# Kernel tuning notes

Measured on AMD Instinct MI355X. Metric: run time of the kernel, lower is better.

The kernel has to match this reference:

```python
"""One inference step of a hybrid decoder trunk (1 layer) for a prompt group and a sample group
sharing the same weights.

Layer (pre-RMSNorm, plain residual adds):
  xn = RMSNorm(h)
  z  = xn @ w_in  (single combined projection; columns partitioned among head groups)
      [ q (8x128) | k (8x128) | v (8x128) | g (1024) | u (1024) | vg (1024) ]
  retention head group (8 heads): rotary q/k, multi-scale decay gamma_h = 1 - 2^(-5-h),
      chunkwise-recurrent form (chunk 128), per-head RMS group norm, swish(g) gate -> 1024 ch
  chunk spatial-gating head group (8 groups x 128 ch): u*(W_s[g] vn + b[g]) inside 128-aligned chunks,
      W_s masked lower-triangular (diagonal included), vn = LayerNorm(gelu(vg)) -> 1024 ch
  h = h + concat(ret, gmlp) @ w_o
  ConvFFN: a = RMSNorm(h) @ w_up (2*D_FF), causal depthwise conv width 3 over positions,
      split -> silu(gate) * up -> @ w_down ; h = h + ffn
  per-layer embedding: h = h + (p[i] @ w_ple_proj) * sigmoid(RMSNorm(h) @ w_ple_gate)
Final RMSNorm.

Inputs:
  x_prompt (BATCH, SEQ, D_MODEL), x_sample (DEC_BATCH, DEC_SEQ, D_MODEL)
  p_prompt (DEPTH, BATCH, SEQ, 256), p_sample (DEPTH, DEC_BATCH, DEC_SEQ, 256)
  state_ret  (DEPTH, DEC_BATCH, RET_HEADS, RET_DK, RET_DV)  retention recurrent matrix state
  state_conv (DEPTH, DEC_BATCH, CONV_W-1, 2*D_FF)          last 2 up-projected rows of the ConvFFN
  weights with leading DEPTH axis, g_final (D_MODEL,)
Outputs (tuple):
  y_prompt          (BATCH, SEQ, D_MODEL)
  y_sample          (DEC_BATCH, DEC_SEQ, D_MODEL)
  ret_state_prompt  (DEPTH, BATCH, RET_HEADS, RET_DK, RET_DV)
  conv_state_prompt (DEPTH, BATCH, CONV_W-1, 2*D_FF)
  ret_state_sample  (DEPTH, DEC_BATCH, RET_HEADS, RET_DK, RET_DV)
  conv_state_sample (DEPTH, DEC_BATCH, CONV_W-1, 2*D_FF)
  gm_v_sample       (DEPTH, DEC_BATCH, DEC_SEQ, GM_WIDTH)  normalised v rows of the new chunk
"""
import math
import jax, jax.numpy as jnp
from jax import lax

D_MODEL = 2048
BATCH = 4
SEQ = 2048
DEPTH = 1
DEC_BATCH = 128
DEC_SEQ = 1
PAST_LEN = 16384

RET_HEADS = 8
RET_DK = 128
RET_DV = 128
RET_QK = RET_HEADS * RET_DK
RET_WIDTH = RET_HEADS * RET_DV
RET_CHUNK = 128
GM_GROUPS = 8
GM_GROUP_DIM = 128
GM_WIDTH = GM_GROUPS * GM_GROUP_DIM
GM_CHUNK = 128
MIX_WIDTH = RET_WIDTH + GM_WIDTH
IN_COLS = 2 * RET_QK + 2 * RET_WIDTH + 2 * GM_WIDTH
D_FF = 5632
CONV_W = 3
PLE_DIM = 256
ROPE_THETA = 10000.0
EPS = 1e-6


_SPLITS = [RET_QK, 2 * RET_QK, 2 * RET_QK + RET_WIDTH, 2 * RET_QK + 2 * RET_WIDTH,
           2 * RET_QK + 2 * RET_WIDTH + GM_WIDTH]


def _rmsnorm(x, g):
    x32 = x.astype(jnp.float32)
    y = x32 * lax.rsqrt(jnp.mean(x32 * x32, axis=-1, keepdims=True) + EPS)
    return (y * g.astype(jnp.float32)).astype(x.dtype)


def _layernorm(x, g, b):
    x32 = x.astype(jnp.float32)
    mu = jnp.mean(x32, axis=-1, keepdims=True)
    xc = x32 - mu
    y = xc * lax.rsqrt(jnp.mean(xc * xc, axis=-1, keepdims=True) + EPS)
    return (y * g.astype(jnp.float32) + b.astype(jnp.float32)).astype(x.dtype)


def _rope(x, pos):
    dh = x.shape[-1]
    half = dh // 2
    inv = ROPE_THETA ** (-jnp.arange(0, dh, 2, dtype=jnp.float32) / dh)
    ang = pos.astype(jnp.float32)[:, None] * inv[None, :]
    cos = jnp.cos(ang)[None, :, None, :]
    sin = jnp.sin(ang)[None, :, None, :]
    x1, x2 = x[..., :half], x[..., half:]
    return jnp.concatenate([x1 * cos - x2 * sin, x2 * cos + x1 * sin], axis=-1)


def _ret_chunk_len(L):
    if L % RET_CHUNK == 0:
        return RET_CHUNK
    if L < RET_CHUNK:
        return L
    return math.gcd(L, RET_CHUNK)


def _retention(q, k, v, S0):
    """Chunkwise-recurrent retention, exactly equal to S_t = gamma S_{t-1} + k_t v_t^T, o_t = q_t S_t.
    q, k: (B, L, H, DK) f32; v: (B, L, H, DV) f32; S0: (B, H, DK, DV) f32."""
    B, L, H, _ = q.shape
    c = _ret_chunk_len(L)
    n = L // c
    log_g = jnp.log1p(-jnp.exp2(-5.0 - jnp.arange(H, dtype=jnp.float32)))
    idx = jnp.arange(c, dtype=jnp.float32)
    diff = idx[:, None] - idx[None, :]
    dmask = jnp.where(diff >= 0, jnp.exp(log_g[:, None, None] * jnp.maximum(diff, 0.0)), 0.0)
    q_dec = jnp.exp(log_g[:, None] * (idx + 1.0))[..., None]
    k_dec = jnp.exp(log_g[:, None] * (c - 1.0 - idx))[..., None]
    c_dec = jnp.exp(log_g * c)[:, None, None]

    def to_chunks(t):
        return t.reshape(B, n, c, H, t.shape[-1]).transpose(1, 0, 3, 2, 4)

    def step(S, xs):
        qc, kc, vc = xs
        sc = jnp.einsum('bhid,bhjd->bhij', qc, kc) * dmask
        o = (jnp.einsum('bhij,bhje->bhie', sc, vc)
             + jnp.einsum('bhid,bhde->bhie', qc * q_dec, S))
        S = S * c_dec + jnp.einsum('bhjd,bhje->bhde', kc * k_dec, vc)
        return S, o

    S, o = lax.scan(step, S0, (to_chunks(q), to_chunks(k), to_chunks(v)))
    o = o.transpose(1, 0, 3, 2, 4).reshape(B, L, H, -1)
    return o, S


def _chunk_spatial(vn, ws, bs):
    """Per-group causal position mixing inside 128-aligned chunks.
    vn: (B, L, GM_WIDTH); ws: (G, C, C); bs: (G, C). Position within chunk = t mod C."""
    B, L, C = vn.shape
    c = L if L <= GM_CHUNK else GM_CHUNK
    Lp = -(-L // c) * c
    if Lp != L:
        vn = jnp.pad(vn, ((0, 0), (0, Lp - L), (0, 0)))
    n = Lp // c
    vr = vn.reshape(B, n, c, GM_GROUPS, GM_GROUP_DIM)
    mask = jnp.tril(jnp.ones((c, c), dtype=bool))
    wm = jnp.where(mask[None], ws[:, :c, :c], 0.0).astype(vn.dtype)
    out = jnp.einsum('gts,bnsgd->bntgd', wm, vr) + bs[:, :c].T.astype(vn.dtype)[None, None, :, :, None]
    return out.reshape(B, Lp, C)[:, :L]


def _layer(h, p, pos, S0, conv_buf, g_attn, w_in, gm_ln_g, gm_ln_b, gm_ws, gm_bs, w_o,
           g_ffn, w_up, conv_w, conv_b, w_down, g_ple, w_ple_gate, w_ple_proj):
    B, L, _ = h.shape
    dt = h.dtype
    xn = _rmsnorm(h, g_attn)
    z = xn @ w_in
    q, k, v, g, u, vg = jnp.split(z, _SPLITS, axis=-1)
    q = _rope(q.reshape(B, L, RET_HEADS, RET_DK).astype(jnp.float32), pos)
    k = _rope(k.reshape(B, L, RET_HEADS, RET_DK).astype(jnp.float32), pos) * (RET_DK ** -0.5)
    v = v.reshape(B, L, RET_HEADS, RET_DV).astype(jnp.float32)
    o, S_new = _retention(q, k, v, S0.astype(jnp.float32))
    o = o * lax.rsqrt(jnp.mean(o * o, axis=-1, keepdims=True) + EPS)
    ret_out = o.reshape(B, L, RET_WIDTH).astype(dt) * jax.nn.silu(g)
    u = jax.nn.gelu(u)
    vn = _layernorm(jax.nn.gelu(vg), gm_ln_g, gm_ln_b)
    gm_out = u * _chunk_spatial(vn, gm_ws, gm_bs)
    h = h + jnp.concatenate([ret_out, gm_out], axis=-1) @ w_o
    a = _rmsnorm(h, g_ffn) @ w_up
    a_ext = jnp.concatenate([conv_buf.astype(dt), a], axis=1)
    ac = (a_ext[:, 0:L] * conv_w[0] + a_ext[:, 1:L + 1] * conv_w[1]
          + a_ext[:, 2:L + 2] * conv_w[2] + conv_b)
    gate, up = jnp.split(ac, 2, axis=-1)
    h = h + (jax.nn.silu(gate) * up) @ w_down
    conv_new = a_ext[:, -(CONV_W - 1):]
    h = h + (p.astype(dt) @ w_ple_proj) * jax.nn.sigmoid(_rmsnorm(h, g_ple) @ w_ple_gate)
    return h, S_new, conv_new, vn


def setup_inputs(seed: int = 0) -> dict:
    key = jax.random.key(seed)
    ks = jax.random.split(key, 24)
    f32 = jnp.float32
    nrm = lambda k, shp, s: jax.random.normal(k, shp, f32) * s
    return {
        "x_prompt": nrm(ks[0], (BATCH, SEQ, D_MODEL), 1.0),
        "x_sample": nrm(ks[1], (DEC_BATCH, DEC_SEQ, D_MODEL), 1.0),
        "p_prompt": nrm(ks[2], (DEPTH, BATCH, SEQ, PLE_DIM), 1.0),
        "p_sample": nrm(ks[3], (DEPTH, DEC_BATCH, DEC_SEQ, PLE_DIM), 1.0),
        "state_ret": nrm(ks[4], (DEPTH, DEC_BATCH, RET_HEADS, RET_DK, RET_DV), 0.3),
        "state_conv": nrm(ks[5], (DEPTH, DEC_BATCH, CONV_W - 1, 2 * D_FF), 1.0),
        "g_attn": 1.0 + nrm(ks[6], (DEPTH, D_MODEL), 0.02),
        "w_in": nrm(ks[7], (DEPTH, D_MODEL, IN_COLS), D_MODEL ** -0.5),
        "gm_ln_g": 1.0 + nrm(ks[8], (DEPTH, GM_WIDTH), 0.02),
        "gm_ln_b": nrm(ks[9], (DEPTH, GM_WIDTH), 0.02),
        "gm_ws": nrm(ks[10], (DEPTH, GM_GROUPS, GM_CHUNK, GM_CHUNK), GM_CHUNK ** -0.5),
        "gm_bs": 1.0 + nrm(ks[11], (DEPTH, GM_GROUPS, GM_CHUNK), 0.02),
        "w_o": nrm(ks[12], (DEPTH, MIX_WIDTH, D_MODEL), MIX_WIDTH ** -0.5),
        "g_ffn": 1.0 + nrm(ks[13], (DEPTH, D_MODEL), 0.02),
        "w_up": nrm(ks[14], (DEPTH, D_MODEL, 2 * D_FF), D_MODEL ** -0.5),
        "conv_w": nrm(ks[15], (DEPTH, CONV_W, 2 * D_FF), CONV_W ** -0.5),
        "conv_b": nrm(ks[16], (DEPTH, 2 * D_FF), 0.02),
        "w_down": nrm(ks[17], (DEPTH, D_FF, D_MODEL), D_FF ** -0.5),
        "g_ple": 1.0 + nrm(ks[18], (DEPTH, D_MODEL), 0.02),
        "w_ple_gate": nrm(ks[19], (DEPTH, D_MODEL, D_MODEL), D_MODEL ** -0.5),
        "w_ple_proj": nrm(ks[20], (DEPTH, PLE_DIM, D_MODEL), PLE_DIM ** -0.5),
        "g_final": 1.0 + nrm(ks[21], (D_MODEL,), 0.02),
    }


def reference(x_prompt, x_sample, p_prompt, p_sample, state_ret, state_conv,
              g_attn, w_in, gm_ln_g, gm_ln_b, gm_ws, gm_bs, w_o, g_ffn, w_up, conv_w, conv_b,
              w_down, g_ple, w_ple_gate, w_ple_proj, g_final):
    Bp, Lp, _ = x_prompt.shape
    Bs, Ls, _ = x_sample.shape
    pos_p = jnp.arange(Lp, dtype=jnp.int32)
    pos_s = PAST_LEN + jnp.arange(Ls, dtype=jnp.int32)
    hp, hs = x_prompt, x_sample
    ret_p, conv_p, ret_s, conv_s, gmv_s = [], [], [], [], []
    for i in range(DEPTH):
        w = (g_attn[i], w_in[i], gm_ln_g[i], gm_ln_b[i], gm_ws[i], gm_bs[i], w_o[i],
             g_ffn[i], w_up[i], conv_w[i], conv_b[i], w_down[i], g_ple[i], w_ple_gate[i], w_ple_proj[i])
        S0p = jnp.zeros((Bp, RET_HEADS, RET_DK, RET_DV), jnp.float32)
        cb0p = jnp.zeros((Bp, CONV_W - 1, 2 * D_FF), x_prompt.dtype)
        hp, Sp, cp, _ = _layer(hp, p_prompt[i], pos_p, S0p, cb0p, *w)
        hs, Ss, cs, vs = _layer(hs, p_sample[i], pos_s, state_ret[i], state_conv[i], *w)
        ret_p.append(Sp.astype(state_ret.dtype))
        conv_p.append(cp.astype(state_conv.dtype))
        ret_s.append(Ss.astype(state_ret.dtype))
        conv_s.append(cs.astype(state_conv.dtype))
        gmv_s.append(vs)
    y_prompt = _rmsnorm(hp, g_final)
    y_sample = _rmsnorm(hs, g_final)
    return (y_prompt, y_sample, jnp.stack(ret_p), jnp.stack(conv_p),
            jnp.stack(ret_s), jnp.stack(conv_s), jnp.stack(gmv_s))
```

## Files before the change

### kernel.hip

```cpp
#include <hip/hip_runtime.h>
#include <hip/hip_cooperative_groups.h>
#include <cstdio>
#include <cstdint>
#include <cmath>
namespace cg = cooperative_groups;

#ifndef MK_N_LAUNCHES
#define MK_N_LAUNCHES 1
#endif

namespace pg8 {
#define PG8_LAS __attribute__((address_space(3)))
typedef unsigned short bf16_t;
typedef short bf16x8 __attribute__((ext_vector_type(8)));
typedef float f32x4 __attribute__((ext_vector_type(4)));
typedef unsigned u32x4 __attribute__((ext_vector_type(4)));
constexpr int BM = 256, BK = 64, HALF = 128, HTB = HALF * BK * 2  , STAGE_BYTES = 8 * HTB, NXCD = 8, WGM = 8;

__host__ __device__ __forceinline__ int lds_byte(int r, int c) { const int st = (r >> 4) * 2 + (c >> 5), rr = r & 15, cc = c & 31, ob = rr * 64 + cc * 2; return st * 1024 + (ob ^ (((ob >> 9) & 1) << 5)); }
__host__ __device__ __forceinline__ void stage_rc(int b, int& R, int& C) { const int st = b / 1024, sb = b % 1024, swz = sb ^ (((sb >> 9) & 1) << 5); R = (st >> 1) * 16 + swz / 64; C = (st & 1) * 32 + (swz % 64) / 2; }
__host__ __device__ __forceinline__ int perm32(int rho) { const int n = rho >> 4, i = rho & 15; return 8 * (i >> 2) + 4 * n + (i & 3); }

struct Unit { int pm, pn; };
struct Gemm { const bf16_t* A; const bf16_t* Bt; int M, N, K; };
// ... 347 lines not shown
                for (int m = 0; m < 4; ++m) atomic_addf(ss3 + row0 + ai * 128 + m * 16, sacc[ai][m]); }
    }
};
struct EpiUp {
    static constexpr bool PERM = false, AFTER_DRAIN = false;
    bf16* act; float* raw; const float* ss1; const float* cw; const float* cb; LAS float* wl;
    __device__ __forceinline__ void operator()(const f32x4 (&acc)[2][2][4][2], const Unit& u, int wr, int wc, int fr, int fq) const {
        const int row0 = u.pm * 256 + wr * 64 + fr;
        LAS float* wb = wl + (wr * 4 + wc) * 256;
        { const int l = fq * 16 + fr, v = l >> 3, c4 = l & 7;
          const float* src = ((v & 3) == 3 ? cb : cw + (v & 3) * NUP) + (v >> 2) * DFF + u.pn * 128 + wc * 32 + 4 * c4;
          *(LAS f32x4*)(wb + v * 32 + 4 * c4) = *(const f32x4*)src; }
        float rs[2][4];
#pragma unroll
        for (int ai = 0; ai < 2; ++ai)
#pragma unroll
            for (int m = 0; m < 4; ++m) rs[ai][m] = __builtin_amdgcn_rsqf(ss1[row0 + ai * 128 + m * 16] * (1.0f / D) + EPS);
#pragma unroll
        for (int n = 0; n < 2; ++n) {
            const int cg_ = u.pn * 128 + wc * 32 + 16 * n + 4 * fq;
            const volatile LAS f32x4* wv = (const volatile LAS f32x4*)(wb + 16 * n + 4 * fq);
#pragma unroll
            for (int ai = 0; ai < 2; ++ai) {
                f32x4 l1g = {0.f, 0.f, 0.f, 0.f}, l2g = l1g, l1u = l1g, l2u = l1g;
#pragma unroll
                for (int m = 0; m < 4; ++m) {
                    const int row = row0 + ai * 128 + m * 16;
                    f32x4 sg;
                    { const f32x4 g = acc[ai][0][m][n] * rs[ai][m];
                      if (m == 0 && fr < 2) *(f32x4*)(raw + ((size_t)(row >> 6) * 4 + 2 + fr) * NUP + cg_) = g;
                      if (m == 3 && fr >= 14) *(f32x4*)(raw + ((size_t)(row >> 6) * 4 + (fr - 14)) * NUP + cg_) = g;
                      f32x4 r1, r2, x1, x2;
#pragma unroll
                      for (int j = 0; j < 4; ++j) { r1[j] = dppf<0x121>(g[j]); r2[j] = dppf<0x122>(g[j]); }
#pragma unroll
                      for (int j = 0; j < 4; ++j) { x1[j] = fr == 0 ? l1g[j] : r1[j]; x2[j] = fr < 2 ? l2g[j] : r2[j]; }
                      l1g = r1; l2g = r2;
                      const f32x4 w0 = wv[0], w1 = wv[8], w2 = wv[16], bb = wv[24];
                      const f32x4 ag = w0 * x2 + w1 * x1 + w2 * g + bb;
#pragma unroll
                      for (int j = 0; j < 4; ++j) sg[j] = silu_(ag[j]);
                      asm volatile("" : "+v"(sg)); }
                    f32x4 o;
                    { const f32x4 up = acc[ai][1][m][n] * rs[ai][m];
                      if (m == 0 && fr < 2) *(f32x4*)(raw + ((size_t)(row >> 6) * 4 + 2 + fr) * NUP + DFF + cg_) = up;
                      if (m == 3 && fr >= 14) *(f32x4*)(raw + ((size_t)(row >> 6) * 4 + (fr - 14)) * NUP + DFF + cg_) = up;
                      f32x4 r1, r2, x1, x2;
#pragma unroll
                      for (int j = 0; j < 4; ++j) { r1[j] = dppf<0x121>(up[j]); r2[j] = dppf<0x122>(up[j]); }
#pragma unroll
                      for (int j = 0; j < 4; ++j) { x1[j] = fr == 0 ? l1u[j] : r1[j]; x2[j] = fr < 2 ? l2u[j] : r2[j]; }
                      l1u = r1; l2u = r2;
                      const f32x4 w0 = wv[32], w1 = wv[40], w2 = wv[48], bb = wv[56];
                      o = (w0 * x2 + w1 * x1 + w2 * up + bb) * sg; }
                    v2u w; w.x = pk2(o[0], o[1]); w.y = pk2(o[2], o[3]);
                    *(v2u*)(act + (size_t)row * DFF + cg_) = w; } } }
    }
};

struct EpiAS {
    static constexpr bool PERM = false, AFTER_DRAIN = false;
    float* as; const float* ss1;
    __device__ __forceinline__ void operator()(const f32x4 (&acc)[2][2][4][2], const Unit& u, int wr, int wc, int fr, int fq) const {
#pragma unroll
        for (int m = 0; m < 4; ++m) { const int s_ = wr * 64 + m * 16 + fr; const float r = __builtin_amdgcn_rsqf(ss1[MP + s_] * (1.0f / D) + EPS);
#pragma unroll
            for (int n = 0; n < 2; ++n) { const int cg_ = u.pn * 128 + wc * 32 + 16 * n + 4 * fq;
                *(f32x4*)(as + (size_t)s_ * NUP + cg_) = acc[0][0][m][n] * r; *(f32x4*)(as + (size_t)s_ * NUP + DFF + cg_) = acc[0][1][m][n] * r; } }
    }
};
struct SampleOrder {
    int idx;
    __device__ __forceinline__ bool next(int i, Unit& u) const { if (i != 0 || idx < 0) return false; u.pm = MP / 256; u.pn = idx; return true; }
    __device__ __forceinline__ void a_ready(const Unit&) const {}
    __device__ __forceinline__ void done(const Unit&) const {}
};

struct ProjOrder {
    int first, nw;
    __device__ __forceinline__ bool next(int i, Unit& u) const { if (first < 0) return false; const int j = first + i * nw; if (j >= (MP / 256 + 1) * (D / 256)) return false; u.pm = j >> 3; u.pn = j & 7; return true; }
    __device__ __forceinline__ void a_ready(const Unit&) const {}
    __device__ __forceinline__ void done(const Unit&) const {}
};
template <int RT, class F>
__device__ __forceinline__ void skinny_gemm(LAS unsigned char* lds, const bf16* A, const bf16* Bt, int N, int K, int u0, int ustride, const F& f) {
    const int tid = threadIdx.x, lane = tid & 63, w = tid >> 6, fr = lane & 15, fq = lane >> 4;
    constexpr int nrb = 8 / RT, ROWS = 16 * RT;
    const int nunits = nrb * (N / 32), kw = K / 8;
    LAS float* red = (LAS float*)lds;
    for (int u = u0; u < nunits; u += ustride) {
        const int rb = u % nrb, cb = u / nrb, row0 = rb * ROWS, col0 = cb * 32;
        f32x4 acc[RT][2];
#pragma unroll
        for (int rt = 0; rt < RT; ++rt) { acc[rt][0] = (f32x4){0.f, 0.f, 0.f, 0.f}; acc[rt][1] = (f32x4){0.f, 0.f, 0.f, 0.f}; }
        const bf16* ap = A + (size_t)(row0 + fr) * K + w * kw + 8 * fq;
        const bf16* bp = Bt + (size_t)(col0 + fr) * K + w * kw + 8 * fq;
        if constexpr (RT <= 2) {
            int k = 0;
            for (; k + 256 <= kw; k += 256) { bf16x8 bq[8][2], aq[8][RT];
#pragma unroll
                for (int kk = 0; kk < 8; ++kk) { bq[kk][0] = *(const bf16x8*)(bp + k + 32 * kk); bq[kk][1] = *(const bf16x8*)(bp + (size_t)16 * K + k + 32 * kk);
#pragma unroll
                    for (int rt = 0; rt < RT; ++rt) aq[kk][rt] = *(const bf16x8*)(ap + (size_t)rt * 16 * K + k + 32 * kk); }
#pragma unroll
                for (int kk = 0; kk < 8; ++kk)
#pragma unroll
                    for (int rt = 0; rt < RT; ++rt) { acc[rt][0] = __builtin_amdgcn_mfma_f32_16x16x32_bf16(bq[kk][0], aq[kk][rt], acc[rt][0], 0, 0, 0); acc[rt][1] = __builtin_amdgcn_mfma_f32_16x16x32_bf16(bq[kk][1], aq[kk][rt], acc[rt][1], 0, 0, 0); } }
            for (; k < kw; k += 32) { const bf16x8 b0 = *(const bf16x8*)(bp + k), b1 = *(const bf16x8*)(bp + (size_t)16 * K + k);
#pragma unroll
                for (int rt = 0; rt < RT; ++rt) { const bf16x8 av = *(const bf16x8*)(ap + (size_t)rt * 16 * K + k);
                    acc[rt][0] = __builtin_amdgcn_mfma_f32_16x16x32_bf16(b0, av, acc[rt][0], 0, 0, 0); acc[rt][1] = __builtin_amdgcn_mfma_f32_16x16x32_bf16(b1, av, acc[rt][1], 0, 0, 0); } }
        } else {
#pragma unroll 2
        for (int k = 0; k < kw; k += 32) {
            const bf16x8 b0 = *(const bf16x8*)(bp + k), b1 = *(const bf16x8*)(bp + (size_t)16 * K + k);
#pragma unroll
            for (int rt = 0; rt < RT; ++rt) { const bf16x8 av = *(const bf16x8*)(ap + (size_t)rt * 16 * K + k);
                acc[rt][0] = __builtin_amdgcn_mfma_f32_16x16x32_bf16(b0, av, acc[rt][0], 0, 0, 0);
                acc[rt][1] = __builtin_amdgcn_mfma_f32_16x16x32_bf16(b1, av, acc[rt][1], 0, 0, 0); }
        }
        }
#pragma unroll
        for (int rt = 0; rt < RT; ++rt)
#pragma unroll
            for (int ct = 0; ct < 2; ++ct) *(LAS f32x4*)(red + (w * ROWS + 16 * rt + fr) * 32 + 16 * ct + 4 * fq) = acc[rt][ct];
        __syncthreads();
#pragma unroll
        for (int it = 0; it < RT; ++it) { const int e = tid + 512 * it, r = e >> 5, c = e & 31; float v = 0.f;
#pragma unroll
            for (int ww = 0; ww < 8; ++ww) v += red[(ww * ROWS + r) * 32 + c];
            f(row0 + r, col0 + c, v); }
        __syncthreads();
    }
}
__device__ __forceinline__ float half_wave_sum(float v) {
#pragma unroll
    for (int o = 1; o < 32; o <<= 1) v += __shfl_xor(v, o);
    return v;
}

__device__ __forceinline__ void transpose_item(const float* W, int K, int N, const float* g, bf16* WT, bool upmap, LAS float* scr, int item, int lane) {
    const int nblk = N / 64, kb = item / nblk, nb = item % nblk, k0 = 64 * kb, n0 = 64 * nb;
    const float* src = W + (size_t)k0 * N + n0 + lane;
#pragma unroll
    for (int h = 0; h < 2; ++h) {
        float v[32];
#pragma unroll
        for (int i = 0; i < 32; ++i) v[i] = __builtin_nontemporal_load(src + (size_t)(32 * h + i) * N);
#pragma unroll
        for (int i = 0; i < 32; ++i) { float x = v[i]; if (g) x *= g[k0 + 32 * h + i]; scr[(32 * h + i) * 65 + lane] = x; }
    }
    LDS_WAIT(); asm volatile("" ::: "memory");
    const int c = lane & 7;
#pragma unroll
    for (int j = 0; j < 8; ++j) { const int n = (lane >> 3) + 8 * j; const LAS float* s = scr + (8 * c) * 65 + n;
        v4u o; o.x = pk2(s[0 * 65], s[1 * 65]); o.y = pk2(s[2 * 65], s[3 * 65]); o.z = pk2(s[4 * 65], s[5 * 65]); o.w = pk2(s[6 * 65], s[7 * 65]);
        int R = n0 + n; if (upmap) { const int half = R >= DFF ? 1 : 0, jj = R - half * DFF; R = 256 * (jj >> 7) + 128 * half + (jj & 127); }
        *(v4u*)(WT + (size_t)R * K + k0 + 8 * c) = o; }
    LDS_WAIT(); asm volatile("" ::: "memory");
}
__device__ __forceinline__ void rms_row_to_bf16(const float* xrow, bf16* orow, int lane) {
    const f32x4* xr = (const f32x4*)xrow + lane;
    f32x4 v[8]; float s = 0.f;
#pragma unroll
    for (int j = 0; j < 8; ++j) { v[j] = xr[64 * j]; s += (v[j][0] * v[j][0] + v[j][1] * v[j][1]) + (v[j][2] * v[j][2] + v[j][3] * v[j][3]); }
    const float r = __builtin_amdgcn_rsqf(wave_sum(s) * (1.0f / D) + EPS);
    v2u* o8 = (v2u*)orow + lane;
#pragma unroll
    for (int j = 0; j < 8; ++j) { v2u w; w.x = pk2(v[j][0] * r, v[j][1] * r); w.y = pk2(v[j][2] * r, v[j][3] * r); o8[64 * j] = w; }
}

__device__ __forceinline__ void mm128(f32x4 (&acc)[8], const LAS bf16* A, const LAS bf16* B, int wave, int fr, int fq) {
#pragma unroll
    for (int ks = 0; ks < 4; ++ks) {
        const bf16x8 a = *(const LAS bf16x8*)(A + (16 * wave + fr) * LDP + 32 * ks + 8 * fq);
#pragma unroll
        for (int ct = 0; ct < 8; ++ct) { const bf16x8 b = *(const LAS bf16x8*)(B + (16 * ct + fr) * LDP + 32 * ks + 8 * fq);
            acc[ct] = __builtin_amdgcn_mfma_f32_16x16x32_bf16(b, a, acc[ct], 0, 0, 0); }
    }
}
template <bool TRANS, bool DEC>
__device__ __forceinline__ void stage_rope(LAS bf16* dst, const bf16* zb, const float* rope, float scale, float l2g, int tid) {
#pragma unroll
    for (int it = 0; it < 2; ++it) { const int idx = tid + 512 * it, j = idx >> 3, d8 = idx & 7;
        const v4u x1 = *(const v4u*)(zb + (size_t)j * NIN + 8 * d8), x2 = *(const v4u*)(zb + (size_t)j * NIN + 64 + 8 * d8);
        const f32x4* rp = (const f32x4*)(rope + (size_t)(j * 64 + 8 * d8) * 2);
        float sc = scale; if (DEC) sc *= __builtin_amdgcn_exp2f(l2g * (float)(127 - j));
        float o1[8], o2[8];
#pragma unroll
        for (int p = 0; p < 4; ++p) { const f32x4 cs = rp[p]; const float a0 = lo16(x1[p]), a1 = hi16(x1[p]), b0 = lo16(x2[p]), b1 = hi16(x2[p]);
            o1[2 * p] = (a0 * cs[0] - b0 * cs[1]) * sc; o2[2 * p] = (b0 * cs[0] + a0 * cs[1]) * sc;
            o1[2 * p + 1] = (a1 * cs[2] - b1 * cs[3]) * sc; o2[2 * p + 1] = (b1 * cs[2] + a1 * cs[3]) * sc; }
        if (!TRANS) { v4u w1, w2;
#pragma unroll
// ... 63 lines not shown
    const int G = gridDim.x, blk = blockIdx.x;
    const int gw = blk * 8 + wave, NGW = G * 8;
    const int gt = blk * 512 + tid, NGT = G * 512;
    unsigned char* ws = a.ws;
#define x_p (a.in[0])
#define x_s (a.in[1])
#define p_p (a.in[2])
#define p_s (a.in[3])
#define state_ret (a.in[4])
#define state_conv (a.in[5])
#define gm_ln_g (a.in[8])
#define gm_ln_b (a.in[9])
#define gm_ws (a.in[10])
#define gm_bs (a.in[11])
#define conv_w (a.in[15])
#define conv_b (a.in[16])
#define g_final (a.in[21])
#define out (a.out)
#define SS1 ((float*)(ws + WS_SS1))
#define SS2 ((float*)(ws + WS_SS2))
#define SS3 ((float*)(ws + WS_SS3))
#define STATS ((float*)(ws + WS_STATS))
#define ROPE ((float*)(ws + WS_ROPE))
#define ROPES ((float*)(ws + WS_ROPES))
#define Win_t ((bf16*)(ws + WS_WIN))
#define Wo_t ((bf16*)(ws + WS_WO))
#define Wup_t ((bf16*)(ws + WS_WUP))
#define Wdn_t ((bf16*)(ws + WS_WDN))
#define Wg_t ((bf16*)(ws + WS_WG))
#define Wp_t ((bf16*)(ws + WS_WP))
#define AB ((bf16*)(ws + WS_AB))
#define PB ((bf16*)(ws + WS_PB))
#define MIX ((bf16*)(ws + WS_MIX))
#define Z ((bf16*)(ws + WS_Z))
#define ACT ((bf16*)(ws + WS_ACT))
#define KV ((float*)(ws + WS_KV))
#define PP ((bf16*)(ws + WS_MIX))
#define RAW ((float*)(ws + WS_RAW))
#define AS ((float*)(ws + WS_AS))

    volatile LAS unsigned* MISC = (volatile LAS unsigned*)(lds + MISC_OFF);
    if (tid < 64) MISC[tid] = 0u;
    __syncthreads();
    XcdBarrier bar; bar.bar = (unsigned*)(ws + WS_BAR); bar.x = 0; bar.st = nullptr;
    if (MK_N_LAUNCHES == 1) bar = xcd_barrier_post((unsigned*)(ws + WS_BAR), MISC + 8);
    const int lo = a.ph_lo, hi = a.ph_hi;
#ifndef PHMASK
#define PHMASK 0xffff
#endif
#define IN(k) (((PHMASK >> (k)) & 1) && lo <= (k) && (k) < hi)
#define SEAM(k) do { if (IN(k) && IN((k) + 1)) { if (a.use_cg) cg::this_grid().sync(); else xcd_barrier(bar); } } while (0)

    if (IN(0)) {
        LAS float* scr = (LAS float*)(lds + wave * 16640);
        constexpr int I_IN = (D / 64) * (NIN / 64), I_O = (D / 64) * (D / 64), I_UP = (D / 64) * (NUP / 64), I_DN = (DFF / 64) * (D / 64), I_G = I_O, I_P = (PLE / 64) * (D / 64);
        constexpr int NITEMS = I_IN + I_O + I_UP + I_DN + I_G + I_P;
        for (int it = gw; it < NITEMS; it += NGW) {
            int r = it;
            if (r < I_UP) { transpose_item(a.in[14], D, NUP, a.in[13], Wup_t, true, scr, r, lane); continue; } r -= I_UP;
            if (r < I_IN) { transpose_item(a.in[7], D, NIN, a.in[6], Win_t, false, scr, r, lane); continue; } r -= I_IN;
            if (r < I_DN) { transpose_item(a.in[17], DFF, D, nullptr, Wdn_t, false, scr, r, lane); continue; } r -= I_DN;
            if (r < I_O) { transpose_item(a.in[12], D, D, nullptr, Wo_t, false, scr, r, lane); continue; } r -= I_O;
            if (r < I_G) { transpose_item(a.in[19], D, D, a.in[18], Wg_t, false, scr, r, lane); continue; } r -= I_G;
            transpose_item(a.in[20], PLE, D, nullptr, Wp_t, false, scr, r, lane);
        }
        for (int m = gw; m < MT; m += NGW) rms_row_to_bf16(m < MP ? x_p + (size_t)m * D : x_s + (size_t)(m - MP) * D, AB + (size_t)m * D, lane);
        for (int i = gt; i < MT * PLE / 4; i += NGT) { const f32x4 v = i < MP * PLE / 4 ? ((const f32x4*)p_p)[i] : ((const f32x4*)p_s)[i - MP * PLE / 4]; v2u w; w.x = pk2(v[0], v[1]); w.y = pk2(v[2], v[3]); ((v2u*)PB)[i] = w; }
        for (int i = gt; i < SEQ * 64 + 64; i += NGT) { const int pos = i < SEQ * 64 ? (i >> 6) : 16384, fi = i & 63;
            const float ang = (float)pos * a.invf[fi]; double t = (double)ang * 0.15915494309189535; t -= __builtin_rint(t); const float rev = (float)t;
            float* dst = i < SEQ * 64 ? ROPE + 2 * (size_t)i : ROPES + 2 * fi; dst[0] = __builtin_amdgcn_cosf(rev); dst[1] = __builtin_amdgcn_sinf(rev); }
        for (int i = gt; i < MT; i += NGT) { SS1[i] = 0.f; SS2[i] = 0.f; SS3[i] = 0.f; }
    }
    SEAM(0);

    if (IN(1)) {
        { pg8::Gemm g{AB, Win_t, MP, NIN, D}; pg8::StaticOrder S; S.init(MP, NIN, G, blk); EpiZ E{Z};
          pg8::gemm_phase<EpiZ, pg8::StaticOrder, true, true>(lds, g, S, E); }
        auto f = [&](int s, int n, float v) { const float o = n < 3072 ? v : (n < 4096 ? silu_(v) : gelu_(v)); Z[(size_t)(MP + s) * NIN + n] = f2bf(o); };
        skinny_gemm<8>(lds, AB + (size_t)MP * D, Win_t, NIN, D, blk, G, f);
    }
    SEAM(1);

    if (IN(2)) {
        { LAS float* qs = (LAS float*)lds; LAS float* ks = qs + 128; LAS float* vs = ks + 128; LAS float* red = vs + 128;
          const int e4 = tid & 31, dg = tid >> 5;
          for (int u = blk; u < MS * NH; u += G) { const int s = u >> 3, h = u & 7; const bf16* zr = Z + (size_t)(MP + s) * NIN;
            const float* S0 = state_ret + (size_t)u * 16384 + 4 * e4; float* S1 = out + O_RETS + (size_t)u * 16384 + 4 * e4;
            f32x4 s0[8];
#pragma unroll
            for (int i = 0; i < 8; ++i) s0[i] = __builtin_nontemporal_load((const f32x4*)(S0 + (dg + 16 * i) * 128));
            if (tid < 64) { const float c = ROPES[2 * tid], sn = ROPES[2 * tid + 1];
                const float q1 = bf2f(zr[128 * h + tid]), q2 = bf2f(zr[128 * h + 64 + tid]), k1 = bf2f(zr[1024 + 128 * h + tid]), k2 = bf2f(zr[1024 + 128 * h + 64 + tid]);
                qs[tid] = q1 * c - q2 * sn; qs[tid + 64] = q2 * c + q1 * sn; ks[tid] = (k1 * c - k2 * sn) * 0.08838834764831845f; ks[tid + 64] = (k2 * c + k1 * sn) * 0.08838834764831845f; }
            else if (tid < 192) vs[tid - 64] = bf2f(zr[2048 + 128 * h + tid - 64]);
            unsigned gg = 0u; if (tid < 64) gg = *(const unsigned*)(zr + 3072 + 128 * h + 2 * tid);
            __syncthreads();
            const float gamma = 1.0f - __builtin_amdgcn_exp2f((float)(-5 - h));
            const f32x4 vv = *(const LAS f32x4*)(vs + 4 * e4); f32x4 o = {0.f, 0.f, 0.f, 0.f};
#pragma unroll
            for (int i = 0; i < 8; ++i) { const int d = dg + 16 * i; const f32x4 sn = s0[i] * gamma + vv * ks[d]; __builtin_nontemporal_store(sn, (f32x4*)(S1 + d * 128)); o += sn * qs[d]; }
            *(LAS f32x4*)(red + dg * 128 + 4 * e4) = o;
            __syncthreads();
            if (tid < 64) { float o0 = 0.f, o1 = 0.f;
#pragma unroll
                for (int i = 0; i < 16; ++i) { o0 += red[i * 128 + 2 * tid]; o1 += red[i * 128 + 2 * tid + 1]; }
                const float r = __builtin_amdgcn_rsqf(wave_sum(o0 * o0 + o1 * o1) * (1.0f / 128.0f) + EPS);
                *(unsigned*)(MIX + (size_t)(MP + s) * D + 128 * h + 2 * tid) = pk2(o0 * r * lo16(gg), o1 * r * hi16(gg)); }
            __syncthreads(); } }
        { LAS bf16* Kt = (LAS bf16*)lds; LAS bf16* Vt = (LAS bf16*)(lds + TILE_B);
          for (int u = blk; u < 512; u += G) { const int b = u >> 7, h = (u >> 4) & 7, c = u & 15; const size_t R0 = (size_t)b * SEQ + 128 * c;
            RopeX kx; RopeCS cs; TileX vx;
            rope_load(kx, Z + R0 * NIN + 1024 + 128 * h, tid); rope_cs_load(cs, ROPE + (size_t)(128 * c) * 128, tid); tile_load(vx, Z + R0 * NIN + 2048 + 128 * h, tid);
            rope_commit<true, true>(Kt, kx, cs, 0.08838834764831845f, a.log2g[h], tid);
            tile_commit_T(Vt, vx, tid);
            __syncthreads();
            f32x4 acc[8];
#pragma unroll
            for (int ct = 0; ct < 8; ++ct) acc[ct] = (f32x4){0.f, 0.f, 0.f, 0.f};
            mm128(acc, Kt, Vt, wave, fr, fq);
            float* kv = KV + (size_t)u * 16384 + (16 * wave + fr) * 128 + 4 * fq;
#pragma unroll
            for (int ct = 0; ct < 8; ++ct) *(f32x4*)(kv + 16 * ct) = acc[ct];
            __syncthreads(); } }
        for (int r0 = gw; r0 < MP; r0 += 2 * NGW) { const int r1 = r0 + NGW;
            const bf16* p0 = Z + (size_t)r0 * NIN + 5120 + 16 * lane; const bf16* p1 = Z + (size_t)(r1 < MP ? r1 : r0) * NIN + 5120 + 16 * lane;
            const v4u xa0 = *(const v4u*)p0, xa1 = *(const v4u*)(p0 + 8), xb0 = *(const v4u*)p1, xb1 = *(const v4u*)(p1 + 8);
            float va[16], vb[16];
#pragma unroll
            for (int j = 0; j < 4; ++j) { va[2 * j] = lo16(xa0[j]); va[2 * j + 1] = hi16(xa0[j]); va[8 + 2 * j] = lo16(xa1[j]); va[8 + 2 * j + 1] = hi16(xa1[j]);
                                          vb[2 * j] = lo16(xb0[j]); vb[2 * j + 1] = hi16(xb0[j]); vb[8 + 2 * j] = lo16(xb1[j]); vb[8 + 2 * j + 1] = hi16(xb1[j]); }
            float sa = 0.f, sb = 0.f;
#pragma unroll
            for (int j = 0; j < 16; ++j) { sa += va[j]; sb += vb[j]; }
            const float ma = wave_sum(sa) * (1.0f / 1024.0f), mb = wave_sum(sb) * (1.0f / 1024.0f); float qa = 0.f, qb = 0.f;
#pragma unroll
            for (int j = 0; j < 16; ++j) { const float da = va[j] - ma, db = vb[j] - mb; qa += da * da; qb += db * db; }
            const float ra = __builtin_amdgcn_rsqf(wave_sum(qa) * (1.0f / 1024.0f) + EPS), rb = __builtin_amdgcn_rsqf(wave_sum(qb) * (1.0f / 1024.0f) + EPS);
            if (lane == 0) { STATS[2 * r0] = ma; STATS[2 * r0 + 1] = ra; if (r1 < MP) { STATS[2 * r1] = mb; STATS[2 * r1 + 1] = rb; } } }
        for (int row = MP + gw; row < MT; row += NGW) { const bf16* p = Z + (size_t)row * NIN + 5120 + 16 * lane; const v4u x0 = *(const v4u*)p, x1 = *(const v4u*)(p + 8);
            const int s_ = row - MP, c0 = 16 * lane, grp = lane >> 3; const float w00 = gm_ws[grp * 16384], b0 = gm_bs[grp * 128];
            const bf16* up = Z + (size_t)row * NIN + 4096 + c0; const v4u u0 = *(const v4u*)up, u1 = *(const v4u*)(up + 8);
            float v[16];
#pragma unroll
            for (int j = 0; j < 4; ++j) { v[2 * j] = lo16(x0[j]); v[2 * j + 1] = hi16(x0[j]); v[8 + 2 * j] = lo16(x1[j]); v[8 + 2 * j + 1] = hi16(x1[j]); }
            float s = 0.f;
#pragma unroll
            for (int j = 0; j < 16; ++j) s += v[j];
            const float mean = wave_sum(s) * (1.0f / 1024.0f); float q = 0.f;
#pragma unroll
            for (int j = 0; j < 16; ++j) { v[j] -= mean; q += v[j] * v[j]; }
            const float rstd = __builtin_amdgcn_rsqf(wave_sum(q) * (1.0f / 1024.0f) + EPS);
            float uu[16];
#pragma unroll
            for (int j = 0; j < 4; ++j) { uu[2 * j] = lo16(u0[j]); uu[2 * j + 1] = hi16(u0[j]); uu[8 + 2 * j] = lo16(u1[j]); uu[8 + 2 * j + 1] = hi16(u1[j]); }
            float vn[16], mo[16];
#pragma unroll
            for (int j = 0; j < 16; ++j) { vn[j] = v[j] * rstd * gm_ln_g[c0 + j] + gm_ln_b[c0 + j]; mo[j] = uu[j] * (w00 * vn[j] + b0); }
            float* gv = out + O_GMV + (size_t)s_ * 1024 + c0;
#pragma unroll
            for (int j = 0; j < 4; ++j) *(f32x4*)(gv + 4 * j) = (f32x4){vn[4 * j], vn[4 * j + 1], vn[4 * j + 2], vn[4 * j + 3]};
            v4u w0, w1;
#pragma unroll
            for (int j = 0; j < 4; ++j) { w0[j] = pk2(mo[2 * j], mo[2 * j + 1]); w1[j] = pk2(mo[8 + 2 * j], mo[8 + 2 * j + 1]); }
            bf16* mp = MIX + (size_t)row * D + 1024 + c0; *(v4u*)mp = w0; *(v4u*)(mp + 8) = w1; }
    }
    SEAM(2);

    if (IN(3)) {
        LAS bf16* T0 = (LAS bf16*)lds; LAS bf16* T1 = (LAS bf16*)(lds + TILE_B); LAS bf16* T2 = (LAS bf16*)(lds + 2 * TILE_B); LAS bf16* T3 = (LAS bf16*)(lds + 3 * TILE_B);
        for (int u = blk; u < 512; u += G) { const int bh = u >> 4, b = bh >> 3, h = bh & 7, c = u < 256 ? (u & 15) : 15 - (u & 15); const size_t R0 = (size_t)b * SEQ + 128 * c; const float l2g = a.log2g[h];
            const int i_ = 16 * wave + fr;
            RopeX qx, kx; RopeCS cs; TileX vx; v2u gg[8];
            const float* kvb = KV + (size_t)bh * 16 * 16384;
            f32x4 tc[8];
#pragma unroll
            for (int i = 0; i < 8; ++i) tc[i] = *(const f32x4*)(kvb + 4 * (tid + 512 * i));
            rope_load(qx, Z + R0 * NIN + 128 * h, tid); rope_load(kx, Z + R0 * NIN + 1024 + 128 * h, tid); rope_cs_load(cs, ROPE + (size_t)(128 * c) * 128, tid); tile_load(vx, Z + R0 * NIN + 2048 + 128 * h, tid);
            rope_commit<false, false>(T0, qx, cs, 1.0f, 0.f, tid);
            rope_commit<false, false>(T1, kx, cs, 0.08838834764831845f, 0.f, tid);
            asm volatile("" ::: "memory");
            { const float Gc = __builtin_amdgcn_exp2f(l2g * 128.0f);
              f32x4 sp[8];
#pragma unroll
              for (int i = 0; i < 8; ++i) sp[i] = (f32x4){0.f, 0.f, 0.f, 0.f};
              for (int j = 0; j < c; ++j) { f32x4 tn[8];
#pragma unroll
                  for (int i = 0; i < 8; ++i) tn[i] = *(const f32x4*)(kvb + (size_t)(j + 1) * 16384 + 4 * (tid + 512 * i));
#pragma unroll
                  for (int i = 0; i < 8; ++i) { sp[i] = sp[i] * Gc + tc[i]; tc[i] = tn[i]; } }
              if (c == 15) {
#pragma unroll
                  for (int i = 0; i < 8; ++i) *(f32x4*)(out + O_RETP + (size_t)bh * 16384 + 4 * (tid + 512 * i)) = sp[i] * Gc + tc[i]; }
#pragma unroll
              for (int i = 0; i < 8; ++i) { const int ch = tid + 512 * i, d = ch >> 5, e4 = ch & 31;
#pragma unroll
                  for (int t = 0; t < 4; ++t) T3[(4 * e4 + t) * LDP + d] = f2bf(sp[i][t]); } }
            tile_commit_T(T2, vx, tid);
            __syncthreads();
            { const bf16* gp = Z + (R0 + i_) * NIN + 3072 + 128 * h + 4 * fq;
#pragma unroll
              for (int ct = 0; ct < 8; ++ct) gg[ct] = *(const v2u*)(gp + 16 * ct); }
            f32x4 acc2[8], acc1[8];
#pragma unroll
            for (int ct = 0; ct < 8; ++ct) { acc2[ct] = (f32x4){0.f, 0.f, 0.f, 0.f}; acc1[ct] = (f32x4){0.f, 0.f, 0.f, 0.f}; }
            mm128(acc2, T0, T3, wave, fr, fq);
            mm128(acc1, T0, T1, wave, fr, fq);
            __syncthreads();
#pragma unroll
            for (int ct = 0; ct < 8; ++ct) { float sv[4];
#pragma unroll
                for (int t = 0; t < 4; ++t) { const int j = 16 * ct + 4 * fq + t; sv[t] = i_ >= j ? acc1[ct][t] * __builtin_amdgcn_exp2f(l2g * (float)(i_ - j)) : 0.f; }
                v2u w; w.x = pk2(sv[0], sv[1]); w.y = pk2(sv[2], sv[3]); *(LAS v2u*)(T1 + i_ * LDP + 16 * ct + 4 * fq) = w; }
            __syncthreads();
#pragma unroll
            for (int ct = 0; ct < 8; ++ct) acc1[ct] = (f32x4){0.f, 0.f, 0.f, 0.f};
            mm128(acc1, T1, T2, wave, fr, fq);
            const float qd = __builtin_amdgcn_exp2f(l2g * (float)(i_ + 1)); float ssq = 0.f;
#pragma unroll
            for (int ct = 0; ct < 8; ++ct) { acc1[ct] = acc1[ct] + acc2[ct] * qd; ssq += (acc1[ct][0] * acc1[ct][0] + acc1[ct][1] * acc1[ct][1]) + (acc1[ct][2] * acc1[ct][2] + acc1[ct][3] * acc1[ct][3]); }
            ssq += __shfl_xor(ssq, 16); ssq += __shfl_xor(ssq, 32);
            const float rn = __builtin_amdgcn_rsqf(ssq * (1.0f / 128.0f) + EPS);
            bf16* mp = MIX + (R0 + i_) * D + 128 * h + 4 * fq;
#pragma unroll
            for (int ct = 0; ct < 8; ++ct) { v2u w;
                w.x = pk2(acc1[ct][0] * rn * lo16(gg[ct].x), acc1[ct][1] * rn * hi16(gg[ct].x)); w.y = pk2(acc1[ct][2] * rn * lo16(gg[ct].y), acc1[ct][3] * rn * hi16(gg[ct].y)); *(v2u*)(mp + 16 * ct) = w; }
            __syncthreads(); }
        for (int u = blk; u < 512; u += G) { const int b = u >> 7, c = (u >> 3) & 15, grp = u & 7; const size_t R0 = (size_t)b * SEQ + 128 * c;
            const int t_ = 16 * wave + fr, d8 = tid & 15;
            f32x4 wl[4][2]; v4u xv[4]; float st[4][2]; v2u uu[8]; float lg[8], lb[8];
#pragma unroll
            for (int it = 0; it < 4; ++it) { const int idx = tid + 512 * it, t = idx >> 4; const float* wp = gm_ws + (size_t)grp * 16384 + t * 128 + 8 * d8;
                wl[it][0] = *(const f32x4*)wp; wl[it][1] = *(const f32x4*)(wp + 4);
                xv[it] = *(const v4u*)(Z + (R0 + t) * NIN + 5120 + 128 * grp + 8 * d8); st[it][0] = STATS[2 * (R0 + t)]; st[it][1] = STATS[2 * (R0 + t) + 1]; }
#pragma unroll
            for (int j = 0; j < 8; ++j) { lg[j] = gm_ln_g[128 * grp + 8 * d8 + j]; lb[j] = gm_ln_b[128 * grp + 8 * d8 + j]; }
            const float bsv = gm_bs[grp * 128 + t_];
#pragma unroll
            for (int it = 0; it < 4; ++it) { const int idx = tid + 512 * it, t = idx >> 4;
                float wv[8] = {wl[it][0][0], wl[it][0][1], wl[it][0][2], wl[it][0][3], wl[it][1][0], wl[it][1][1], wl[it][1][2], wl[it][1][3]};
#pragma unroll
                for (int j = 0; j < 8; ++j) if (8 * d8 + j > t) wv[j] = 0.f;
                v4u w; w.x = pk2(wv[0], wv[1]); w.y = pk2(wv[2], wv[3]); w.z = pk2(wv[4], wv[5]); w.w = pk2(wv[6], wv[7]); *(LAS v4u*)(T0 + t * LDP + 8 * d8) = w;
                const float mean = st[it][0], rstd = st[it][1];
#pragma unroll
                for (int p = 0; p < 4; ++p) { T1[(8 * d8 + 2 * p) * LDP + t] = f2bf((lo16(xv[it][p]) - mean) * rstd * lg[2 * p] + lb[2 * p]); T1[(8 * d8 + 2 * p + 1) * LDP + t] = f2bf((hi16(xv[it][p]) - mean) * rstd * lg[2 * p + 1] + lb[2 * p + 1]); } }
            __syncthreads();
            { const bf16* up = Z + (R0 + t_) * NIN + 4096 + 128 * grp + 4 * fq;
#pragma unroll
              for (int ct = 0; ct < 8; ++ct) uu[ct] = *(const v2u*)(up + 16 * ct); }
            f32x4 acc[8];
#pragma unroll
            for (int ct = 0; ct < 8; ++ct) acc[ct] = (f32x4){0.f, 0.f, 0.f, 0.f};
            mm128(acc, T0, T1, wave, fr, fq);
            bf16* mp = MIX + (R0 + t_) * D + 1024 + 128 * grp + 4 * fq;
#pragma unroll
            for (int ct = 0; ct < 8; ++ct) { v2u w;
                w.x = pk2((acc[ct][0] + bsv) * lo16(uu[ct].x), (acc[ct][1] + bsv) * hi16(uu[ct].x)); w.y = pk2((acc[ct][2] + bsv) * lo16(uu[ct].y), (acc[ct][3] + bsv) * hi16(uu[ct].y)); *(v2u*)(mp + 16 * ct) = w; }
            __syncthreads(); }
    }
    SEAM(3);

    if (IN(4)) {
        { pg8::Gemm g{MIX, Wo_t, MP, D, D}; pg8::StaticOrder S; S.init(MP, D, G, blk); EpiRes<false> E{x_p, AB, SS1};
          pg8::gemm_phase<EpiRes<false>, pg8::StaticOrder, true, true>(lds, g, S, E); }
        auto f = [&](int s, int n, float v) { const float o = x_s[(size_t)s * D + n] + v; AB[(size_t)(MP + s) * D + n] = f2bf(o);
            const float q = half_wave_sum(o * o); if ((lane & 31) == 0) atomic_addf(SS1 + MP + s, q); };
        skinny_gemm<2>(lds, MIX + (size_t)MP * D, Wo_t, D, D, blk, G, f);
    }
    SEAM(4);

    if (IN(5)) {
        { pg8::Gemm g{AB, Wup_t, MP, NUP, D}; pg8::StaticOrder S; S.init(MP, NUP, G, blk); EpiUp E{ACT, RAW, SS1, conv_w, conv_b, (LAS float*)(lds + 131072)};
          pg8::gemm_phase<EpiUp, pg8::StaticOrder, true, true>(lds, g, S, E); }
        { pg8::Gemm g{AB, Wup_t, MP + 256, NUP, D}; SampleOrder S{(blk >= 128 && blk - 128 < NUP / 256) ? blk - 128 : -1}; EpiAS E{AS, SS1};
          pg8::gemm_phase<EpiAS, SampleOrder, true, true>(lds, g, S, E); }
        { int Kp = PLE; asm volatile("" : "+s"(Kp));
          constexpr int nbusy = (MP / 256 * (NUP / 256) + NUP / 256) - 5 * 256;
          pg8::Gemm g{PB, Wp_t, MP + 256, D, Kp}; ProjOrder S{blk >= nbusy ? blk - nbusy : -1, 256 - nbusy}; EpiPP E{PP};
          pg8::gemm_phase<EpiPP, ProjOrder, true, true>(lds, g, S, E); }
    }
    SEAM(5);

    if (IN(6)) {
        for (int i = gt; i < 128 * 2 * (DFF / 4); i += NGT) { const int c4 = i % (DFF / 4), gr = i / (DFF / 4), rr = gr & 1, Gp = gr >> 1, c = 4 * c4; const bool first = (Gp & 31) == 0;
            const float* rg = RAW + (size_t)Gp * 4 * NUP; const float* rp = rg - 4 * NUP; const f32x4 z4 = {0.f, 0.f, 0.f, 0.f};
            f32x4 a0g, a0u, a1g, a1u, a2g, a2u;
            a0g = *(const f32x4*)(rg + (2 + rr) * NUP + c); a0u = *(const f32x4*)(rg + (2 + rr) * NUP + DFF + c);
            if (rr) { a1g = *(const f32x4*)(rg + 2 * NUP + c); a1u = *(const f32x4*)(rg + 2 * NUP + DFF + c); a2g = first ? z4 : *(const f32x4*)(rp + NUP + c); a2u = first ? z4 : *(const f32x4*)(rp + NUP + DFF + c); }
            else { a1g = first ? z4 : *(const f32x4*)(rp + NUP + c); a1u = first ? z4 : *(const f32x4*)(rp + NUP + DFF + c); a2g = first ? z4 : *(const f32x4*)(rp + c); a2u = first ? z4 : *(const f32x4*)(rp + DFF + c); }
            const f32x4 ag = *(const f32x4*)(conv_w + c) * a2g + *(const f32x4*)(conv_w + NUP + c) * a1g + *(const f32x4*)(conv_w + 2 * NUP + c) * a0g + *(const f32x4*)(conv_b + c);
            const f32x4 au = *(const f32x4*)(conv_w + DFF + c) * a2u + *(const f32x4*)(conv_w + NUP + DFF + c) * a1u + *(const f32x4*)(conv_w + 2 * NUP + DFF + c) * a0u + *(const f32x4*)(conv_b + DFF + c);
            v2u w; w.x = pk2(silu_(ag[0]) * au[0], silu_(ag[1]) * au[1]); w.y = pk2(silu_(ag[2]) * au[2], silu_(ag[3]) * au[3]);
            *(v2u*)(ACT + (size_t)(64 * Gp + rr) * DFF + c) = w; }
        for (int i = gt; i < MS * (DFF / 4); i += NGT) { const int c4 = i % (DFF / 4), s = i / (DFF / 4), c = 4 * c4;
            const float* sc0 = state_conv + (size_t)s * 2 * NUP; const float* sc1 = sc0 + NUP; const float* as = AS + (size_t)s * NUP;
            const f32x4 a0g = *(const f32x4*)(as + c), a0u = *(const f32x4*)(as + DFF + c), a1g = *(const f32x4*)(sc1 + c), a1u = *(const f32x4*)(sc1 + DFF + c), a2g = *(const f32x4*)(sc0 + c), a2u = *(const f32x4*)(sc0 + DFF + c);
            const f32x4 ag = *(const f32x4*)(conv_w + c) * a2g + *(const f32x4*)(conv_w + NUP + c) * a1g + *(const f32x4*)(conv_w + 2 * NUP + c) * a0g + *(const f32x4*)(conv_b + c);
            const f32x4 au = *(const f32x4*)(conv_w + DFF + c) * a2u + *(const f32x4*)(conv_w + NUP + DFF + c) * a1u + *(const f32x4*)(conv_w + 2 * NUP + DFF + c) * a0u + *(const f32x4*)(conv_b + DFF + c);
            v2u w; w.x = pk2(silu_(ag[0]) * au[0], silu_(ag[1]) * au[1]); w.y = pk2(silu_(ag[2]) * au[2], silu_(ag[3]) * au[3]);
            *(v2u*)(ACT + (size_t)(MP + s) * DFF + c) = w;
            float* cs = out + O_CONVS + (size_t)s * 2 * NUP; *(f32x4*)(cs + c) = a1g; *(f32x4*)(cs + DFF + c) = a1u; *(f32x4*)(cs + NUP + c) = a0g; *(f32x4*)(cs + NUP + DFF + c) = a0u; }
        for (int i = gt; i < 4 * 2 * (NUP / 4); i += NGT) { const int c4 = i % (NUP / 4), bk = i / (NUP / 4), b = bk >> 1, k = bk & 1;
            *(f32x4*)(out + O_CONVP + (size_t)bk * NUP + 4 * c4) = *(const f32x4*)(RAW + ((size_t)(32 * b + 31) * 4 + k) * NUP + 4 * c4); }
    }
    SEAM(6);

    if (IN(7)) {
        { pg8::Gemm g{ACT, Wdn_t, MP, D, DFF}; pg8::StaticOrder S; S.init(MP, D, G, blk); EpiRes<true> E{nullptr, AB, SS2};
          pg8::gemm_phase<EpiRes<true>, pg8::StaticOrder, true, true>(lds, g, S, E); }
        auto f = [&](int s, int n, float v) { const size_t o_ = (size_t)(MP + s) * D + n; const float o = bf2f(AB[o_]) + v; AB[o_] = f2bf(o);
            const float q = half_wave_sum(o * o); if ((lane & 31) == 0) atomic_addf(SS2 + MP + s, q); };
        skinny_gemm<2>(lds, ACT + (size_t)MP * DFF, Wdn_t, D, DFF, blk, G, f);
    }
    SEAM(7);

    if (IN(8)) {
#ifndef T_B
        { pg8::Gemm g{AB, Wg_t, MP, D, D}; pg8::StaticOrder S; S.init(MP, D, G, blk); EpiGate E{PP, AB, out, SS2, SS3};
          pg8::gemm_phase<EpiGate, pg8::StaticOrder, true, true>(lds, g, S, E); }
#endif
#ifndef T_D
        auto f2 = [&](int s, int n, float v) { const size_t o_ = (size_t)(MP + s) * D + n; const float r2 = __builtin_amdgcn_rsqf(SS2[MP + s] * (1.0f / D) + EPS);
            const float o = bf2f(AB[o_]) + bf2f(PP[o_]) * sigmoid_(r2 * v); out[o_] = o; const float q = half_wave_sum(o * o); if ((lane & 31) == 0) atomic_addf(SS3 + MP + s, q); };
        skinny_gemm<2>(lds, AB + (size_t)MP * D, Wg_t, D, D, blk, G, f2);
#endif
    }
    SEAM(8);

    if (IN(9)) {
        for (int m = gw; m < MT; m += NGW) { f32x4* hr = (f32x4*)(out + (size_t)m * D) + lane; const f32x4* gr = (const f32x4*)g_final + lane;
            const float r = __builtin_amdgcn_rsqf(SS3[m] * (1.0f / D) + EPS);
#pragma unroll
            for (int j = 0; j < 8; ++j) hr[64 * j] = hr[64 * j] * gr[64 * j] * r; }
    }
#undef IN
#undef SEAM
}
#undef x_p
#undef x_s
#undef p_p
#undef p_s
#undef state_ret
#undef state_conv
#undef gm_ln_g
#undef gm_ln_b
#undef gm_ws
#undef gm_bs
#undef conv_w
#undef conv_b
#undef g_final
#undef out
#undef SS1
#undef SS2
#undef SS3
#undef STATS
#undef ROPE
#undef ROPES
#undef Win_t
#undef Wo_t
#undef Wup_t
#undef Wdn_t
#undef Wg_t
#undef Wp_t
#undef AB
#undef PB
#undef MIX
#undef Z
#undef ACT
#undef KV
#undef PP
#undef RAW
#undef AS

extern "C" void kernel_launch(void* const* d_in, const int* in_sizes, int n_in, void* d_out, int out_size, void* d_ws, size_t ws_size, hipStream_t stream) {
    static int grid = 0;
    if (grid == 0) {
        if (n_in != 22 || out_size != (int)O_END || ws_size < WS_END) { fprintf(stderr, "kernel_launch: unexpected shapes: n_in %d out %d ws %zu\n", n_in, out_size, ws_size); grid = -1; return; }
        int dev = 0, cus = 0, per_cu = 0;
        if (hipGetDevice(&dev) != hipSuccess || hipDeviceGetAttribute(&cus, hipDeviceAttributeMultiprocessorCount, dev) != hipSuccess) { grid = -1; return; }
        if (hipFuncSetAttribute((const void*)mk_fwd, hipFuncAttributeMaxDynamicSharedMemorySize, LDS_BYTES) != hipSuccess) { fprintf(stderr, "kernel_launch: hipFuncSetAttribute failed\n"); grid = -1; return; }
        if (hipOccupancyMaxActiveBlocksPerMultiprocessor(&per_cu, (const void*)mk_fwd, 512, LDS_BYTES) != hipSuccess || per_cu < 1) fprintf(stderr, "kernel_launch: occupancy query says %d\n", per_cu);
        (void)hipGetLastError();
        grid = cus;
        if (grid != 256) fprintf(stderr, "kernel_launch: %d CUs (built for 256)\n", grid);
    }
    if (grid < 0) return;
    if (hipMemsetAsync((char*)d_ws + WS_BAR, 0, BAR_BYTES, stream) != hipSuccess) { fprintf(stderr, "kernel_launch: memset failed\n"); return; }
    Params p{};
    for (int i = 0; i < 22; ++i) p.in[i] = (const float*)d_in[i];
    p.out = (float*)d_out; p.ws = (unsigned char*)d_ws;
    for (int h = 0; h < 8; ++h) p.log2g[h] = (float)std::log2(1.0 - std::exp2(-5.0 - (double)h));
    for (int i = 0; i < 64; ++i) p.invf[i] = powf(10000.0f, -(float)i / 64.0f);
    p.use_cg = 0; p.pad = 0;
#if MK_N_LAUNCHES == 1
    void* args[] = {&p};
#ifdef PROBE_K
    p.ph_lo = 0; p.ph_hi = PROBE_K + 1;
    (void)hipLaunchCooperativeKernel((const void*)mk_fwd, dim3(grid), dim3(512), args, LDS_BYTES, stream);
    if (hipMemsetAsync((char*)d_ws + WS_BAR, 0, BAR_BYTES, stream) != hipSuccess) return;
#endif
    p.ph_lo = 0; p.ph_hi = NPHASE;
    hipError_t e = hipLaunchCooperativeKernel((const void*)mk_fwd, dim3(grid), dim3(512), args, LDS_BYTES, stream);
    if (e != hipSuccess) fprintf(stderr, "kernel_launch: cooperative launch failed: %s\n", hipGetErrorString(e));
#else
    for (int ph = 0; ph < NPHASE; ++ph) { p.ph_lo = ph; p.ph_hi = ph + 1; hipLaunchKernelGGL(mk_fwd, dim3(grid), dim3(512), LDS_BYTES, stream, p); }
#endif
}
```

Before: 1.145 ms.

## Batch skinny GEMM loads, interleave phase-2 work by block parity, double-row final norm

The skinny GEMM inner loop is factored into a batched-load helper, and a special path loads 11 k-steps at once when kw is 704 (the D_FF down-projection) to increase memory-level parallelism. Phase 2 now runs its two independent sub-tasks (sample retention step and prompt K/V/gMLP work) in opposite order on odd and even blocks to balance load across the grid. The final RMSNorm hoists the gain vector into registers and processes two rows per wave to overlap loads. The wider batches raise register pressure, which could lower occupancy.

```diff
diff --git a/kernel.hip b/kernel.hip
--- a/kernel.hip
+++ b/kernel.hip
@@ -453,6 +453,18 @@
     __device__ __forceinline__ void a_ready(const Unit&) const {}
     __device__ __forceinline__ void done(const Unit&) const {}
 };
+template <int RT, int NK>
+__device__ __forceinline__ void skinny_batch(f32x4 (&acc)[RT][2], const bf16* ap, const bf16* bp, int K) {
+    bf16x8 bq[NK][2], aq[NK][RT];
+#pragma unroll
+    for (int kk = 0; kk < NK; ++kk) { bq[kk][0] = *(const bf16x8*)(bp + 32 * kk); bq[kk][1] = *(const bf16x8*)(bp + (size_t)16 * K + 32 * kk);
+#pragma unroll
+        for (int rt = 0; rt < RT; ++rt) aq[kk][rt] = *(const bf16x8*)(ap + (size_t)rt * 16 * K + 32 * kk); }
+#pragma unroll
+    for (int kk = 0; kk < NK; ++kk)
+#pragma unroll
+        for (int rt = 0; rt < RT; ++rt) { acc[rt][0] = __builtin_amdgcn_mfma_f32_16x16x32_bf16(bq[kk][0], aq[kk][rt], acc[rt][0], 0, 0, 0); acc[rt][1] = __builtin_amdgcn_mfma_f32_16x16x32_bf16(bq[kk][1], aq[kk][rt], acc[rt][1], 0, 0, 0); }
+}
 template <int RT, class F>
 __device__ __forceinline__ void skinny_gemm(LAS unsigned char* lds, const bf16* A, const bf16* Bt, int N, int K, int u0, int ustride, const F& f) {
     const int tid = threadIdx.x, lane = tid & 63, w = tid >> 6, fr = lane & 15, fq = lane >> 4;
@@ -468,19 +480,9 @@
         const bf16* bp = Bt + (size_t)(col0 + fr) * K + w * kw + 8 * fq;
         if constexpr (RT <= 2) {
             int k = 0;
-            for (; k + 256 <= kw; k += 256) { bf16x8 bq[8][2], aq[8][RT];
-#pragma unroll
-                for (int kk = 0; kk < 8; ++kk) { bq[kk][0] = *(const bf16x8*)(bp + k + 32 * kk); bq[kk][1] = *(const bf16x8*)(bp + (size_t)16 * K + k + 32 * kk);
-#pragma unroll
-                    for (int rt = 0; rt < RT; ++rt) aq[kk][rt] = *(const bf16x8*)(ap + (size_t)rt * 16 * K + k + 32 * kk); }
-#pragma unroll
-                for (int kk = 0; kk < 8; ++kk)
-#pragma unroll
-                    for (int rt = 0; rt < RT; ++rt) { acc[rt][0] = __builtin_amdgcn_mfma_f32_16x16x32_bf16(bq[kk][0], aq[kk][rt], acc[rt][0], 0, 0, 0); acc[rt][1] = __builtin_amdgcn_mfma_f32_16x16x32_bf16(bq[kk][1], aq[kk][rt], acc[rt][1], 0, 0, 0); } }
-            for (; k < kw; k += 32) { const bf16x8 b0 = *(const bf16x8*)(bp + k), b1 = *(const bf16x8*)(bp + (size_t)16 * K + k);
-#pragma unroll
-                for (int rt = 0; rt < RT; ++rt) { const bf16x8 av = *(const bf16x8*)(ap + (size_t)rt * 16 * K + k);
-                    acc[rt][0] = __builtin_amdgcn_mfma_f32_16x16x32_bf16(b0, av, acc[rt][0], 0, 0, 0); acc[rt][1] = __builtin_amdgcn_mfma_f32_16x16x32_bf16(b1, av, acc[rt][1], 0, 0, 0); } }
+            if (kw == 704) { skinny_batch<RT, 11>(acc, ap, bp, K); skinny_batch<RT, 11>(acc, ap + 352, bp + 352, K); k = 704; }
+            for (; k + 256 <= kw; k += 256) skinny_batch<RT, 8>(acc, ap + k, bp + k, K);
+            for (; k < kw; k += 32) skinny_batch<RT, 1>(acc, ap + k, bp + k, K);
         } else {
 #pragma unroll 2
         for (int k = 0; k < kw; k += 32) {
@@ -710,6 +712,8 @@
     SEAM(1);
 
     if (IN(2)) {
+        for (int pass = 0; pass < 2; ++pass) {
+        if ((pass ^ (blk & 1)) == 0) {
         { LAS float* qs = (LAS float*)lds; LAS float* ks = qs + 128; LAS float* vs = ks + 128; LAS float* red = vs + 128;
           const int e4 = tid & 31, dg = tid >> 5;
           for (int u = blk; u < MS * NH; u += G) { const int s = u >> 3, h = u & 7; const bf16* zr = Z + (size_t)(MP + s) * NIN;
@@ -735,6 +739,7 @@
                 const float r = __builtin_amdgcn_rsqf(wave_sum(o0 * o0 + o1 * o1) * (1.0f / 128.0f) + EPS);
                 *(unsigned*)(MIX + (size_t)(MP + s) * D + 128 * h + 2 * tid) = pk2(o0 * r * lo16(gg), o1 * r * hi16(gg)); }
             __syncthreads(); } }
+        } else {
         { LAS bf16* Kt = (LAS bf16*)lds; LAS bf16* Vt = (LAS bf16*)(lds + TILE_B);
           for (int u = blk; u < 512; u += G) { const int b = u >> 7, h = (u >> 4) & 7, c = u & 15; const size_t R0 = (size_t)b * SEQ + 128 * c;
             RopeX kx; RopeCS cs; TileX vx;
@@ -791,6 +796,7 @@
 #pragma unroll
             for (int j = 0; j < 4; ++j) { w0[j] = pk2(mo[2 * j], mo[2 * j + 1]); w1[j] = pk2(mo[8 + 2 * j], mo[8 + 2 * j + 1]); }
             bf16* mp = MIX + (size_t)row * D + 1024 + c0; *(v4u*)mp = w0; *(v4u*)(mp + 8) = w1; }
+        } }
     }
     SEAM(2);
 
@@ -956,10 +962,20 @@
     SEAM(8);
 
     if (IN(9)) {
-        for (int m = gw; m < MT; m += NGW) { f32x4* hr = (f32x4*)(out + (size_t)m * D) + lane; const f32x4* gr = (const f32x4*)g_final + lane;
-            const float r = __builtin_amdgcn_rsqf(SS3[m] * (1.0f / D) + EPS);
-#pragma unroll
-            for (int j = 0; j < 8; ++j) hr[64 * j] = hr[64 * j] * gr[64 * j] * r; }
+        { const f32x4* gr = (const f32x4*)g_final + lane; f32x4 gv[8];
+#pragma unroll
+          for (int j = 0; j < 8; ++j) gv[j] = gr[64 * j];
+          for (int m0 = gw; m0 < MT; m0 += 2 * NGW) { const int m1 = m0 + NGW; const bool two = m1 < MT;
+            f32x4* h0 = (f32x4*)(out + (size_t)m0 * D) + lane; f32x4* h1 = (f32x4*)(out + (size_t)(two ? m1 : m0) * D) + lane;
+            f32x4 a0[8], a1[8];
+#pragma unroll
+            for (int j = 0; j < 8; ++j) { a0[j] = h0[64 * j]; a1[j] = h1[64 * j]; }
+            const float r0 = __builtin_amdgcn_rsqf(SS3[m0] * (1.0f / D) + EPS), r1 = __builtin_amdgcn_rsqf(SS3[two ? m1 : m0] * (1.0f / D) + EPS);
+#pragma unroll
+            for (int j = 0; j < 8; ++j) h0[64 * j] = a0[j] * gv[j] * r0;
+            if (two) {
+#pragma unroll
+                for (int j = 0; j < 8; ++j) h1[64 * j] = a1[j] * gv[j] * r1; } } }
     }
 #undef IN
 #undef SEAM
```

Result: no change. 1.140 ms (-0.5%).
